# Optimization experiments

Hardware: AMD Instinct MI355X
Metric: run time of the kernel (lower is better)

Reference implementation:

```python
"""Two layers of a chunk-causal hybrid streaming-encoder trunk.

Each layer = (parallel-branch token-mixer sub-layer) then (squared-ReLU MLP sub-layer),
both with DeepNorm post-normalisation x <- LN(alpha*x + gate_c * sublayer(u)) and
adaLN conditioning (shift/scale/gate from the per-sequence vector c).
Token-mixer branches (all read the same modulated, normalised input u):
  A multi-scale causal pooling (windows 2/4/8/16, cumulative-sum form, minus token)
  B chunked attention over own chunk + 8 previous chunks with clipped relative bias
  C Conformer convolution module (GLU -> causal depthwise conv 31 -> LN -> swish)
Branches are projected to D_MODEL, merged with per-channel sigmoid gates, then one
output projection.
Inputs: x (BATCH, SEQ, D_MODEL), c (BATCH, D_MODEL), per-layer weights stacked on a
leading DEPTH axis. Output: (BATCH, SEQ, D_MODEL).
"""
import jax, jax.numpy as jnp
from jax import lax
import numpy as np

D_MODEL = 1024
BATCH = 8
SEQ = 4096
DEPTH = 2

CHUNK = 64
POOL_WINDOWS = (2, 4, 8, 16)
POOL_GROUP = 64
D_POOL = POOL_GROUP * len(POOL_WINDOWS)
N_HEADS = 8
HEAD_DIM = 64
D_ATTN = N_HEADS * HEAD_DIM
N_PREV_CHUNKS = 8
BAND = (N_PREV_CHUNKS + 1) * CHUNK
REL_CLIP = 128
N_REL = 2 * REL_CLIP + 1
D_CONV = 256
CONV_WIDTH = 31
D_FF = 4 * D_MODEL
N_BRANCH = 3
IN_SIZES = (D_POOL, D_ATTN, D_ATTN, D_ATTN, 2 * D_CONV, N_BRANCH * D_MODEL)
IN_SPLITS = tuple(int(v) for v in np.cumsum(IN_SIZES)[:-1])
D_IN = int(sum(IN_SIZES))
ALPHA = (2.0 * DEPTH) ** 0.25
BETA = (8.0 * DEPTH) ** -0.25
LN_EPS = 1e-5
NEG_INF = -1e30


def layer_norm(x, g=None, b=None):
    xf = x.astype(jnp.float32)
    mu = jnp.mean(xf, axis=-1, keepdims=True)
    var = jnp.mean(jnp.square(xf - mu), axis=-1, keepdims=True)
    y = (xf - mu) * lax.rsqrt(var + LN_EPS)
    if g is not None:
        y = y * g.astype(jnp.float32) + b.astype(jnp.float32)
    return y.astype(x.dtype)


def pool_mixer(a, w_pool, pool_scale):
    B, S, _ = a.shape
    t = jnp.arange(S)
    outs = []
    for gi, w in enumerate(POOL_WINDOWS):
        xg = a[..., gi * POOL_GROUP:(gi + 1) * POOL_GROUP].astype(jnp.float32)
        cs = jnp.cumsum(xg, axis=1)
        cs_lag = jnp.pad(cs, ((0, 0), (w, 0), (0, 0)))[:, :S]
        count = jnp.minimum(t + 1, w).astype(jnp.float32)[None, :, None]
        outs.append((cs - cs_lag) / count - xg)
    p = jnp.stack(outs, axis=2).astype(a.dtype)
    p = jnp.einsum('bsgc,gcd->bsgd', p, w_pool).reshape(B, S, D_POOL)
    return p * pool_scale


def chunk_attention(q, k, v, rel_bias):
    B, S, _ = q.shape
    nc = S // CHUNK
    q = q.reshape(B, nc, CHUNK, N_HEADS, HEAD_DIM) * (HEAD_DIM ** -0.5)
    pad = ((0, 0), (N_PREV_CHUNKS * CHUNK, 0), (0, 0))
    kc = jnp.pad(k, pad).reshape(B, nc + N_PREV_CHUNKS, CHUNK, N_HEADS, HEAD_DIM)
    vc = jnp.pad(v, pad).reshape(B, nc + N_PREV_CHUNKS, CHUNK, N_HEADS, HEAD_DIM)
    band_idx = jnp.arange(nc)[:, None] + jnp.arange(N_PREV_CHUNKS + 1)[None, :]
    kb = kc[:, band_idx].reshape(B, nc, BAND, N_HEADS, HEAD_DIM)
    vb = vc[:, band_idx].reshape(B, nc, BAND, N_HEADS, HEAD_DIM)
    s = jnp.einsum('bnqhd,bnkhd->bnhqk', q, kb).astype(jnp.float32)
    qi = jnp.arange(CHUNK)[:, None]
    kj = jnp.arange(BAND)[None, :]
    rel = jnp.clip(N_PREV_CHUNKS * CHUNK + qi - kj, -REL_CLIP, REL_CLIP) + REL_CLIP
    bias = rel_bias[:, rel].astype(jnp.float32)
    key_pos = jnp.arange(nc)[:, None] * CHUNK + kj - N_PREV_CHUNKS * CHUNK
    valid = (key_pos >= 0)[None, :, None, None, :]
    s = jnp.where(valid, s + bias[None, None], NEG_INF)
    p = jax.nn.softmax(s, axis=-1).astype(vb.dtype)
    o = jnp.einsum('bnhqk,bnkhd->bnqhd', p, vb)
    return o.reshape(B, S, D_ATTN)


def conv_module(cin, conv_w, conv_b, ln_g, ln_b):
    h = cin[..., :D_CONV] * jax.nn.sigmoid(cin[..., D_CONV:])
    h = jnp.pad(h, ((0, 0), (CONV_WIDTH - 1, 0), (0, 0)))
    h = lax.conv_general_dilated(h, conv_w[:, None, :].astype(h.dtype), window_strides=(1,),
                                 padding='VALID', dimension_numbers=('NWC', 'WIO', 'NWC'),
                                 feature_group_count=D_CONV) + conv_b
    return jax.nn.silu(layer_norm(h, ln_g, ln_b))


def setup_inputs(seed: int = 0) -> dict:
    key = jax.random.key(seed)
    ks = jax.random.split(key, 26)
    L, D = DEPTH, D_MODEL

    def nrm(k, shape, scale):
        return jax.random.normal(k, shape, jnp.float32) * scale

    return {
        'x': nrm(ks[0], (BATCH, SEQ, D), 1.0),
        'c': nrm(ks[1], (BATCH, D), 1.0),
        'w_ada': nrm(ks[2], (L, D, 6 * D), 0.5 * D ** -0.5),
        'b_ada': nrm(ks[3], (L, 6 * D), 0.02),
        'w_in': nrm(ks[4], (L, D, D_IN), D ** -0.5),
        'b_gate': nrm(ks[5], (L, N_BRANCH * D), 0.1),
        'w_pool': nrm(ks[6], (L, len(POOL_WINDOWS), POOL_GROUP, POOL_GROUP), POOL_GROUP ** -0.5),
        'pool_scale': 1.0 + nrm(ks[7], (L, D_POOL), 0.1),
        'rel_bias': nrm(ks[8], (L, N_HEADS, N_REL), 0.1),
        'conv_w': nrm(ks[9], (L, CONV_WIDTH, D_CONV), CONV_WIDTH ** -0.5),
        'conv_b': nrm(ks[10], (L, D_CONV), 0.02),
        'conv_ln_g': 1.0 + nrm(ks[11], (L, D_CONV), 0.05),
        'conv_ln_b': nrm(ks[12], (L, D_CONV), 0.02),
        'w_br_pool': nrm(ks[13], (L, D_POOL, D), BETA * D_POOL ** -0.5),
        'w_br_attn': nrm(ks[14], (L, D_ATTN, D), BETA * D_ATTN ** -0.5),
        'w_br_conv': nrm(ks[15], (L, D_CONV, D), BETA * D_CONV ** -0.5),
        'w_o': nrm(ks[16], (L, D, D), BETA * D ** -0.5),
        'ln_mix_g': 1.0 + nrm(ks[17], (L, D), 0.05),
        'ln_mix_b': nrm(ks[18], (L, D), 0.02),
        'w_ff1': nrm(ks[19], (L, D, D_FF), D ** -0.5),
        'b_ff1': nrm(ks[20], (L, D_FF), 0.02),
        'w_ff2': nrm(ks[21], (L, D_FF, D), BETA * D_FF ** -0.5),
        'b_ff2': nrm(ks[22], (L, D), 0.02),
        'ln_ff_g': 1.0 + nrm(ks[23], (L, D), 0.05),
        'ln_ff_b': nrm(ks[24], (L, D), 0.02),
    }


def reference(x, c, w_ada, b_ada, w_in, b_gate, w_pool, pool_scale, rel_bias, conv_w, conv_b,
              conv_ln_g, conv_ln_b, w_br_pool, w_br_attn, w_br_conv, w_o, ln_mix_g, ln_mix_b,
              w_ff1, b_ff1, w_ff2, b_ff2, ln_ff_g, ln_ff_b):
    B, S, _ = x.shape
    c_act = jax.nn.silu(c)
    for l in range(DEPTH):
        mod = (c_act @ w_ada[l] + b_ada[l])[:, None, :]
        sh_m, sc_m, g_m, sh_f, sc_f, g_f = jnp.split(mod, 6, axis=-1)

        u = layer_norm(x) * (1 + sc_m) + sh_m
        z = u @ w_in[l]
        z_pool, z_q, z_k, z_v, z_conv, z_gate = jnp.split(z, IN_SPLITS, axis=-1)
        y_pool = pool_mixer(z_pool, w_pool[l], pool_scale[l]) @ w_br_pool[l]
        y_attn = chunk_attention(z_q, z_k, z_v, rel_bias[l]) @ w_br_attn[l]
        y_conv = conv_module(z_conv, conv_w[l], conv_b[l], conv_ln_g[l], conv_ln_b[l]) @ w_br_conv[l]
        gates = jax.nn.sigmoid(z_gate + b_gate[l]).reshape(B, S, N_BRANCH, D_MODEL)
        merged = gates[:, :, 0] * y_pool + gates[:, :, 1] * y_attn + gates[:, :, 2] * y_conv
        mix_out = merged @ w_o[l]
        x = layer_norm(ALPHA * x + g_m * mix_out, ln_mix_g[l], ln_mix_b[l])

        u = layer_norm(x) * (1 + sc_f) + sh_f
        h = jnp.square(jax.nn.relu(u @ w_ff1[l] + b_ff1[l]))
        ff_out = h @ w_ff2[l] + b_ff2[l]
        x = layer_norm(ALPHA * x + g_f * ff_out, ln_ff_g[l], ln_ff_b[l])
    return x
```

## Files before the change

kernel.hip:

```cpp
#include <hip/hip_runtime.h>
#include <hip/hip_cooperative_groups.h>
#include <cstdio>
#include <cstdint>
namespace cg = cooperative_groups;

#ifndef MK_ONE_LAUNCH
#define MK_ONE_LAUNCH 1
#endif

#define LAS __attribute__((address_space(3)))
typedef unsigned short bf16_t;
typedef short bf16x8 __attribute__((ext_vector_type(8)));
typedef float f32x4 __attribute__((ext_vector_type(4)));
typedef float f32x16 __attribute__((ext_vector_type(16)));
typedef unsigned u32x4 __attribute__((ext_vector_type(4)));
typedef unsigned u32x2 __attribute__((ext_vector_type(2)));

constexpr int M = 32768, D = 1024, SEQ = 4096, DFF = 4096, DEPTH = 2;
constexpr int ZM_LD = 1792, ZG_LD = 3072;
constexpr int NWIN = 4864;
constexpr float ALPHA = 1.4142135623730951f;
constexpr float LN_EPS = 1e-5f;
constexpr float LOG2E = 1.4426950408889634f;
constexpr float QSCALE = 0.125f * LOG2E;
// ... 93 lines not shown
    PG8_WAIT_V(6); PG8_BAR;
    for (;;) {
        const bool has_next = S.next(ui + 1, nxt);
        const char* nA = has_next ? (const char*)g.A + (size_t)nxt.pm * tA : cA; const char* nB = has_next ? (const char*)g.Bt + (size_t)nxt.pn * tB : cB;
        for (int t = 0; t < nt; t += 2) {
            const bool last = (t == nt - 2);
            const char* a1 = cA + (size_t)(t + 1) * kstep;
            const char* a2 = last ? nA : cA + (size_t)(t + 2) * kstep; const char* b2 = last ? nB : cB + (size_t)(t + 2) * kstep;
            const char* a3 = a2 + kstep; const char* b3 = b2 + kstep;
            PG8_LDB(B0, 0, 0); PG8_LDB(B1, 0, 1); PG8_SCHED; PG8_LDA(At, 0, 0); PG8_STAGE(PG8_SA(1, 1), a1 + hA, voffA);
            PG8_WAIT_V(8); PG8_WAIT_L(0); PG8_BAR; PG8_MMA(0, 0, At, B0); PG8_MMA(0, 1, At, B1); PG8_BAR; PG8_SCHED;
            PG8_LDA(At, 0, 1); PG8_STAGE(PG8_SB(0, 0), b2, voffB); PG8_STAGE(PG8_SB(0, 1), b2 + hB, voffB); PG8_STAGE(PG8_SA(0, 0), a2, voffA);
            PG8_WAIT_V(8); PG8_WAIT_L(0); PG8_BAR; PG8_MMA(1, 0, At, B0); PG8_MMA(1, 1, At, B1); PG8_BAR; PG8_SCHED;
            PG8_LDB(B0, 1, 0); PG8_LDB(B1, 1, 1); PG8_SCHED; PG8_LDA(At, 1, 0); PG8_STAGE(PG8_SA(0, 1), a2 + hA, voffA);
            PG8_WAIT_V(8); PG8_WAIT_L(0); PG8_BAR; PG8_MMA(0, 0, At, B0); PG8_MMA(0, 1, At, B1); PG8_BAR; PG8_SCHED;
            PG8_LDA(At, 1, 1); PG8_STAGE(PG8_SB(1, 0), b3, voffB); PG8_STAGE(PG8_SB(1, 1), b3 + hB, voffB); PG8_STAGE(PG8_SA(1, 0), a3, voffA);
            PG8_WAIT_V(8); PG8_WAIT_L(0); PG8_BAR; PG8_MMA(1, 0, At, B0); PG8_MMA(1, 1, At, B1); PG8_BAR; PG8_SCHED;
        }
        if (wr == 0) PG8_BAR;
        E(acc, cur, wr, wc, fr, fq);
        if (!has_next) break;
#pragma unroll
        for (int a = 0; a < 2; ++a)
#pragma unroll
            for (int b = 0; b < 2; ++b)
#pragma unroll
                for (int m = 0; m < 4; ++m)
#pragma unroll
                    for (int n = 0; n < 2; ++n) acc[a][b][m][n] = (f32x4){0.f, 0.f, 0.f, 0.f};
        cur = nxt; cA = nA; cB = nB; ++ui;
        if (wr == 1) PG8_BAR;
    }
    PG8_WAIT_V(0);
    PG8_BAR;
#undef PG8_SA
#undef PG8_SB
#undef PG8_STAGE
#undef PG8_LDA
#undef PG8_LDB
#undef PG8_MMA
#undef PG8_WAIT_V
#undef PG8_WAIT_L
#undef PG8_BAR
#undef PG8_SCHED
}

struct EpiZ {
    static constexpr bool PERM = true;
    bf16_t* zm; bf16_t* zg; const float* bgate;
    __device__ __forceinline__ void operator()(const Acc& acc, const Unit& u, int wr, int wc, int fr, int fq) const {
        const int row0 = u.pm * BM + wr * 64 + fr;
        if (u.pn < 7) {
            const float sc = (u.pn == 1 || u.pn == 2) ? QSCALE : 1.f;
            const int col0 = u.pn * BM + wc * 32 + 8 * fq;
#pragma unroll
            for (int ai = 0; ai < 2; ++ai)
#pragma unroll
                for (int m = 0; m < 4; ++m) { bf16_t* rowp = zm + (size_t)(row0 + ai * HALF + m * 16) * ZM_LD + col0;
#pragma unroll
                    for (int bj = 0; bj < 2; ++bj) { const f32x4 v0 = acc[ai][bj][m][0] * sc, v1 = acc[ai][bj][m][1] * sc;
                        u32x4 w; w.x = cvt_pk_bf16(v0[0], v0[1]); w.y = cvt_pk_bf16(v0[2], v0[3]); w.z = cvt_pk_bf16(v1[0], v1[1]); w.w = cvt_pk_bf16(v1[2], v1[3]);
                        *(u32x4*)(rowp + bj * HALF) = w; } }
        } else {
            const int col0 = (u.pn - 7) * BM + wc * 32 + 8 * fq;
            f32x4 bv[2][2];
#pragma unroll
            for (int bj = 0; bj < 2; ++bj)
#pragma unroll
                for (int n = 0; n < 2; ++n) bv[bj][n] = *(const f32x4*)(bgate + col0 + bj * HALF + 4 * n);
#pragma unroll
            for (int ai = 0; ai < 2; ++ai)
#pragma unroll
                for (int m = 0; m < 4; ++m) { bf16_t* rowp = zg + (size_t)(row0 + ai * HALF + m * 16) * ZG_LD + col0;
#pragma unroll
                    for (int bj = 0; bj < 2; ++bj) { f32x4 v0 = acc[ai][bj][m][0] + bv[bj][0], v1 = acc[ai][bj][m][1] + bv[bj][1];
#pragma unroll
                        for (int e = 0; e < 4; ++e) { v0[e] = sigmoid_f(v0[e]); v1[e] = sigmoid_f(v1[e]); }
                        u32x4 w; w.x = cvt_pk_bf16(v0[0], v0[1]); w.y = cvt_pk_bf16(v0[2], v0[3]); w.z = cvt_pk_bf16(v1[0], v1[1]); w.w = cvt_pk_bf16(v1[2], v1[3]);
                        *(u32x4*)(rowp + bj * HALF) = w; } }
        }
    }
};
template <int ACT> struct EpiBf16 {
    static constexpr bool PERM = true;
    bf16_t* O; int ldc; const float* bias;
    __device__ __forceinline__ void operator()(const Acc& acc, const Unit& u, int wr, int wc, int fr, int fq) const {
        const int row0 = u.pm * BM + wr * 64 + fr, col0 = u.pn * BM + wc * 32 + 8 * fq;
        f32x4 bv[2][2];
#pragma unroll
        for (int bj = 0; bj < 2; ++bj)
#pragma unroll
            for (int n = 0; n < 2; ++n) bv[bj][n] = ACT ? *(const f32x4*)(bias + col0 + bj * HALF + 4 * n) : (f32x4){0.f, 0.f, 0.f, 0.f};
#pragma unroll
        for (int ai = 0; ai < 2; ++ai)
#pragma unroll
            for (int m = 0; m < 4; ++m) { bf16_t* rowp = O + (size_t)(row0 + ai * HALF + m * 16) * ldc + col0;
#pragma unroll
                for (int bj = 0; bj < 2; ++bj) { f32x4 v0 = acc[ai][bj][m][0] + bv[bj][0], v1 = acc[ai][bj][m][1] + bv[bj][1];
                    if (ACT) {
#pragma unroll
                        for (int e = 0; e < 4; ++e) { const float a = fmaxf(v0[e], 0.f), b = fmaxf(v1[e], 0.f); v0[e] = a * a; v1[e] = b * b; } }
                    u32x4 w; w.x = cvt_pk_bf16(v0[0], v0[1]); w.y = cvt_pk_bf16(v0[2], v0[3]); w.z = cvt_pk_bf16(v1[0], v1[1]); w.w = cvt_pk_bf16(v1[2], v1[3]);
                    *(u32x4*)(rowp + bj * HALF) = w; } }
    }
};
struct EpiGate {
    static constexpr bool PERM = true;
    bf16_t* mg; const bf16_t* zg; int first;
    __device__ __forceinline__ void operator()(const Acc& acc, const Unit& u, int wr, int wc, int fr, int fq) const {
        const int row0 = u.pm * BM + wr * 64 + fr, col0 = u.pn * BM + wc * 32 + 8 * fq;
#pragma unroll
        for (int ai = 0; ai < 2; ++ai)
#pragma unroll
            for (int m = 0; m < 4; ++m) { const size_t r = (size_t)(row0 + ai * HALF + m * 16);
#pragma unroll
                for (int bj = 0; bj < 2; ++bj) {
                    const u32x4 gv = *(const u32x4*)(zg + r * ZG_LD + col0 + bj * HALF);
                    bf16_t* mp = mg + r * D + col0 + bj * HALF;
                    u32x4 ov = (u32x4){0u, 0u, 0u, 0u}; if (!first) ov = *(const u32x4*)mp;
                    const f32x4 a0 = acc[ai][bj][m][0], a1 = acc[ai][bj][m][1];
                    u32x4 w;
                    w.x = cvt_pk_bf16(bf_lo(ov.x) + bf_lo(gv.x) * a0[0], bf_hi(ov.x) + bf_hi(gv.x) * a0[1]);
                    w.y = cvt_pk_bf16(bf_lo(ov.y) + bf_lo(gv.y) * a0[2], bf_hi(ov.y) + bf_hi(gv.y) * a0[3]);
                    w.z = cvt_pk_bf16(bf_lo(ov.z) + bf_lo(gv.z) * a1[0], bf_hi(ov.z) + bf_hi(gv.z) * a1[1]);
                    w.w = cvt_pk_bf16(bf_lo(ov.w) + bf_lo(gv.w) * a1[2], bf_hi(ov.w) + bf_hi(gv.w) * a1[3]);
                    *(u32x4*)mp = w; } }
    }
};
struct EpiRes {
    static constexpr bool PERM = false;
    const float* xin; float* out; const float* gvec; const float* bias;
    __device__ __forceinline__ void operator()(const Acc& acc, const Unit& u, int wr, int wc, int fr, int fq) const {
        const int row0 = u.pm * BM + wr * 64 + fr, col0 = u.pn * BM + wc * 32 + 4 * fq;
        const float* gp = gvec + (size_t)(u.pm >> 4) * 6144;
#pragma unroll
        for (int bj = 0; bj < 2; ++bj)
#pragma unroll
            for (int n = 0; n < 2; ++n) { const int col = col0 + bj * HALF + n * 16;
                const f32x4 gv = *(const f32x4*)(gp + col); const f32x4 bv = bias ? *(const f32x4*)(bias + col) : (f32x4){0.f, 0.f, 0.f, 0.f};
#pragma unroll
                for (int ai = 0; ai < 2; ++ai)
#pragma unroll
                    for (int m = 0; m < 4; ++m) { const size_t off = (size_t)(row0 + ai * HALF + m * 16) * D + col;
                        const f32x4 xv = *(const f32x4*)(xin + off);
                        *(f32x4*)(out + off) = xv * ALPHA + gv * (acc[ai][bj][m][n] + bv); } }
    }
};
}

struct Args { const float* in[25]; float* out; unsigned char* ws; int ph_lo, ph_hi; };
enum { I_X = 0, I_C, I_WADA, I_BADA, I_WIN, I_BGATE, I_WPOOL, I_PSCALE, I_RELB, I_CONVW, I_CONVB, I_CLNG, I_CLNB, I_WBP, I_WBA, I_WBC, I_WO, I_LMG, I_LMB, I_W1, I_B1, I_W2, I_B2, I_LFG, I_LFB };

__device__ __forceinline__ void tr_item(const float* W, int N, int k0, int n0, bf16_t* dst, int dK, LAS float* scr, int lane) {
#pragma unroll 8
    for (int i = 0; i < 32; ++i) { const int kk = 2 * i + (lane >> 5); scr[kk * 33 + (lane & 31)] = W[(size_t)(k0 + kk) * N + n0 + (lane & 31)]; }
    LDS_WAIT();
    const int c = lane & 7;
#pragma unroll
    for (int j = 0; j < 4; ++j) { const int n = (lane >> 3) + 8 * j; const LAS float* s = scr + (8 * c) * 33 + n;
        u32x4 o; o.x = f2bf(s[0 * 33]) | (f2bf(s[1 * 33]) << 16); o.y = f2bf(s[2 * 33]) | (f2bf(s[3 * 33]) << 16); o.z = f2bf(s[4 * 33]) | (f2bf(s[5 * 33]) << 16); o.w = f2bf(s[6 * 33]) | (f2bf(s[7 * 33]) << 16);
        *(u32x4*)(dst + (size_t)n * dK + 8 * c) = o; }
    LDS_WAIT();
}

template <int MODE>
__device__ __forceinline__ void ln_pass(const float* src, float* dst, bf16_t* u, const float* g, const float* bb, const float* modsc, const float* modsh, int gw, int ngw, int lane) {
    for (int row0 = gw * 16; row0 < M; row0 += ngw * 16) {
        const int batch = row0 >> 12;
        f32x4 gv[4], bv[4], scv[4], shv[4];
#pragma unroll
        for (int j = 0; j < 4; ++j) {
            if (MODE >= 1) { gv[j] = *(const f32x4*)(g + 4 * lane + 256 * j); bv[j] = *(const f32x4*)(bb + 4 * lane + 256 * j); }
            if (MODE != 2) { scv[j] = *(const f32x4*)(modsc + (size_t)batch * 6144 + 4 * lane + 256 * j) + 1.f; shv[j] = *(const f32x4*)(modsh + (size_t)batch * 6144 + 4 * lane + 256 * j); }
        }
        f32x4 nv[4];
#pragma unroll
        for (int j = 0; j < 4; ++j) nv[j] = *(const f32x4*)(src + (size_t)row0 * D + 4 * lane + 256 * j);
        for (int r = 0; r < 16; ++r) {
            const size_t off = (size_t)(row0 + r) * D + 4 * lane;
            f32x4 v[4];
#pragma unroll
            for (int j = 0; j < 4; ++j) v[j] = nv[j];
            if (r < 15) {
#pragma unroll
                for (int j = 0; j < 4; ++j) nv[j] = *(const f32x4*)(src + off + D + 256 * j);
            }
            float s = 0.f;
#pragma unroll
            for (int j = 0; j < 4; ++j) s += (v[j].x + v[j].y) + (v[j].z + v[j].w);
            float mean = wave_sum(s) * (1.f / D), s2 = 0.f;
#pragma unroll
            for (int j = 0; j < 4; ++j) { v[j] = v[j] - mean; s2 += (v[j].x * v[j].x + v[j].y * v[j].y) + (v[j].z * v[j].z + v[j].w * v[j].w); }
            float rstd = 1.f / sqrtf(wave_sum(s2) * (1.f / D) + LN_EPS);
            if (MODE >= 1) {
                s = 0.f;
#pragma unroll
                for (int j = 0; j < 4; ++j) { v[j] = v[j] * rstd * gv[j] + bv[j]; *(f32x4*)(dst + off + 256 * j) = v[j]; s += (v[j].x + v[j].y) + (v[j].z + v[j].w); }
                if (MODE == 1) {
                    mean = wave_sum(s) * (1.f / D); s2 = 0.f;
#pragma unroll
                    for (int j = 0; j < 4; ++j) { v[j] = v[j] - mean; s2 += (v[j].x * v[j].x + v[j].y * v[j].y) + (v[j].z * v[j].z + v[j].w * v[j].w); }
                    rstd = 1.f / sqrtf(wave_sum(s2) * (1.f / D) + LN_EPS);
                }
            }
            if (MODE != 2) {
#pragma unroll
                for (int j = 0; j < 4; ++j) { const f32x4 o = v[j] * rstd * scv[j] + shv[j]; u32x2 w; w.x = cvt_pk_bf16(o.x, o.y); w.y = cvt_pk_bf16(o.z, o.w); *(u32x2*)(u + off + 256 * j) = w; }
            }
        }
    }
}

__device__ __forceinline__ void attn_wave(const bf16_t* zm, const bf16_t* vt, bf16_t* bcat, const LAS float* rb  , int b, int n, int h, int qh, int lane) {
    const int r32 = lane & 31, hi = lane >> 5;
    const size_t tok0 = (size_t)b * SEQ + (size_t)n * 64;
    const bf16_t* qp = zm + (tok0 + qh * 32 + r32) * ZM_LD + 256 + h * 64 + hi * 8;
    bf16x8 qf[4];
#pragma unroll
    for (int d0 = 0; d0 < 4; ++d0) qf[d0] = *(const bf16x8*)(qp + d0 * 16);
    const int pi = (r32 & ~12) | ((r32 & 4) << 1) | ((r32 & 8) >> 1);
    float m_run = -1e30f, l_run = 0.f;
    f32x16 o[2];
#pragma unroll
    for (int r = 0; r < 16; ++r) { o[0][r] = 0.f; o[1][r] = 0.f; }
    const int qi = qh * 32 + r32;
    const int jlo = n < 8 ? 8 - n : 0;
    for (int j = jlo; j <= 8; ++j) {
        const int delta = 8 - j;
        const size_t kt0 = tok0 - (size_t)delta * 64;
        bf16x8 kf[2][4], vf[2][4];
#pragma unroll
        for (int kb = 0; kb < 2; ++kb) { const bf16_t* kp = zm + (kt0 + kb * 32 + pi) * ZM_LD + 768 + h * 64 + hi * 8;
#pragma unroll
            for (int d0 = 0; d0 < 4; ++d0) kf[kb][d0] = *(const bf16x8*)(kp + d0 * 16); }
#pragma unroll
        for (int db = 0; db < 2; ++db) { const bf16_t* vp = vt + (size_t)(h * 64 + db * 32 + r32) * M + kt0 + hi * 8;
#pragma unroll
            for (int c = 0; c < 4; ++c) vf[db][c] = *(const bf16x8*)(vp + c * 16); }
        f32x16 s[2];
#pragma unroll
        for (int kb = 0; kb < 2; ++kb) {
#pragma unroll
            for (int r = 0; r < 16; ++r) s[kb][r] = 0.f;
#pragma unroll
            for (int d0 = 0; d0 < 4; ++d0) s[kb] = __builtin_amdgcn_mfma_f32_32x32x16_bf16(kf[kb][d0], qf[d0], s[kb], 0, 0, 0);
        }
        if (delta >= 3) {
            const float cb = rb[256];
#pragma unroll
            for (int kb = 0; kb < 2; ++kb)
#pragma unroll
                for (int r = 0; r < 16; ++r) s[kb][r] += cb;
        } else {
            const int base = delta * 64 + qi - 8 * hi;
#pragma unroll
            for (int kb = 0; kb < 2; ++kb)
#pragma unroll
                for (int r = 0; r < 16; ++r) { int dd = base - (kb * 32 + 16 * (r >> 3) + (r & 7)); dd = dd > 128 ? 128 : dd; s[kb][r] += rb[dd + 128]; }
        }
        float mx = s[0][0];
#pragma unroll
        for (int kb = 0; kb < 2; ++kb)
#pragma unroll
            for (int r = 0; r < 16; ++r) mx = fmaxf(mx, s[kb][r]);
        mx = fmaxf(mx, __shfl_xor(mx, 32));
        const float m_new = fmaxf(m_run, mx);
        const float f = __builtin_amdgcn_exp2f(m_run - m_new);
        m_run = m_new;
        float ps = 0.f;
#pragma unroll
        for (int kb = 0; kb < 2; ++kb)
#pragma unroll
            for (int r = 0; r < 16; ++r) { s[kb][r] = __builtin_amdgcn_exp2f(s[kb][r] - m_new); ps += s[kb][r]; }
        l_run = l_run * f + ps;
#pragma unroll
        for (int r = 0; r < 16; ++r) { o[0][r] *= f; o[1][r] *= f; }
        bf16x8 pf[4];
#pragma unroll
        for (int c = 0; c < 4; ++c) { const int kb = c >> 1, s8 = (c & 1) * 8; u32x4 w;
            w.x = cvt_pk_bf16(s[kb][s8 + 0], s[kb][s8 + 1]); w.y = cvt_pk_bf16(s[kb][s8 + 2], s[kb][s8 + 3]); w.z = cvt_pk_bf16(s[kb][s8 + 4], s[kb][s8 + 5]); w.w = cvt_pk_bf16(s[kb][s8 + 6], s[kb][s8 + 7]);
            pf[c] = __builtin_bit_cast(bf16x8, w); }
#pragma unroll
        for (int db = 0; db < 2; ++db)
#pragma unroll
            for (int c = 0; c < 4; ++c) o[db] = __builtin_amdgcn_mfma_f32_32x32x16_bf16(vf[db][c], pf[c], o[db], 0, 0, 0);
    }
    const float l = l_run + __shfl_xor(l_run, 32);
    const float inv = 1.f / l;
    bf16_t* op = bcat + (tok0 + qh * 32 + r32) * D + 256 + h * 64 + 4 * hi;
#pragma unroll
    for (int db = 0; db < 2; ++db)
#pragma unroll
        for (int g4 = 0; g4 < 4; ++g4) { u32x2 w; w.x = cvt_pk_bf16(o[db][4 * g4 + 0] * inv, o[db][4 * g4 + 1] * inv); w.y = cvt_pk_bf16(o[db][4 * g4 + 2] * inv, o[db][4 * g4 + 3] * inv);
            *(u32x2*)(op + db * 32 + 8 * g4) = w; }
}


template <int W>
__device__ __forceinline__ void pool_item(const bf16_t* zm, bf16_t* ub, int r, int c0) {
    const int t = r & (SEQ - 1), cnt = (t + 1) < W ? (t + 1) : W;
    const bf16_t* p = zm + (size_t)r * ZM_LD + c0;
    u32x4 v[W];
#pragma unroll
    for (int i = 0; i < W; ++i) { v[i] = (u32x4){0u, 0u, 0u, 0u}; if (i < cnt) v[i] = *(const u32x4*)(p - (size_t)i * ZM_LD); }
    float s[8];
#pragma unroll
    for (int e = 0; e < 8; ++e) s[e] = 0.f;
#pragma unroll
    for (int i = 0; i < W; ++i) { s[0] += bf_lo(v[i].x); s[1] += bf_hi(v[i].x); s[2] += bf_lo(v[i].y); s[3] += bf_hi(v[i].y); s[4] += bf_lo(v[i].z); s[5] += bf_hi(v[i].z); s[6] += bf_lo(v[i].w); s[7] += bf_hi(v[i].w); }
    const float inv = 1.f / (float)cnt;
    u32x4 o; o.x = cvt_pk_bf16(s[0] * inv - bf_lo(v[0].x), s[1] * inv - bf_hi(v[0].x)); o.y = cvt_pk_bf16(s[2] * inv - bf_lo(v[0].y), s[3] * inv - bf_hi(v[0].y));
    o.z = cvt_pk_bf16(s[4] * inv - bf_lo(v[0].z), s[5] * inv - bf_hi(v[0].z)); o.w = cvt_pk_bf16(s[6] * inv - bf_lo(v[0].w), s[7] * inv - bf_hi(v[0].w));
    *(u32x4*)(ub + (size_t)r * D + c0) = o;
}

__device__ __forceinline__ void conv_unit(LAS unsigned char* lds, const bf16_t* zm, bf16_t* bcat, const float* cw, const float* cb, const float* lg, const float* lb, int unit, int tid, int wave, int lane) {
    LAS float* hbuf = (LAS float*)(lds + 16384);
    LAS float* obuf = (LAS float*)(lds + 16384 + 62 * 256 * 4);
    const int b = unit >> 7, t0 = (unit & 127) * 32;
    for (int it = tid; it < 62 * 32; it += 512) {
        const int i = it >> 5, c8 = (it & 31) * 8, t = t0 - 30 + i;
        f32x4 h0 = (f32x4){0.f, 0.f, 0.f, 0.f}, h1 = h0;
        if (t >= 0) {
            const bf16_t* p = zm + ((size_t)b * SEQ + t) * ZM_LD + 1280 + c8;
            const u32x4 av = *(const u32x4*)p, gv = *(const u32x4*)(p + 256);
            h0 = (f32x4){bf_lo(av.x) * sigmoid_f(bf_lo(gv.x)), bf_hi(av.x) * sigmoid_f(bf_hi(gv.x)), bf_lo(av.y) * sigmoid_f(bf_lo(gv.y)), bf_hi(av.y) * sigmoid_f(bf_hi(gv.y))};
            h1 = (f32x4){bf_lo(av.z) * sigmoid_f(bf_lo(gv.z)), bf_hi(av.z) * sigmoid_f(bf_hi(gv.z)), bf_lo(av.w) * sigmoid_f(bf_lo(gv.w)), bf_hi(av.w) * sigmoid_f(bf_hi(gv.w))};
        }
        *(LAS f32x4*)(hbuf + i * 256 + c8) = h0; *(LAS f32x4*)(hbuf + i * 256 + c8 + 4) = h1;
    }
    __syncthreads();
    {
        const int c = tid & 255, th = tid >> 8;
        float w[31];
#pragma unroll
        for (int j = 0; j < 31; ++j) w[j] = cw[j * 256 + c];
        float acc[16]; const float bias = cb[c];
#pragma unroll
        for (int tt = 0; tt < 16; ++tt) acc[tt] = bias;
#pragma unroll
        for (int i = 0; i < 46; ++i) { const float hv = hbuf[(th * 16 + i) * 256 + c];
#pragma unroll
            for (int tt = 0; tt < 16; ++tt) { if (i - tt >= 0 && i - tt <= 30) acc[tt] += hv * w[i - tt]; } }
#pragma unroll
        for (int tt = 0; tt < 16; ++tt) obuf[(th * 16 + tt) * 256 + c] = acc[tt];
    }
    __syncthreads();
    {
        const f32x4 g4 = *(const f32x4*)(lg + 4 * lane), b4 = *(const f32x4*)(lb + 4 * lane);
#pragma unroll
        for (int k = 0; k < 4; ++k) { const int tok = wave * 4 + k;
            f32x4 v = *(const LAS f32x4*)(obuf + tok * 256 + 4 * lane);
            const float mean = wave_sum((v.x + v.y) + (v.z + v.w)) * (1.f / 256.f);
            v = v - mean;
            const float var = wave_sum((v.x * v.x + v.y * v.y) + (v.z * v.z + v.w * v.w)) * (1.f / 256.f);
            const float rstd = 1.f / sqrtf(var + LN_EPS);
            f32x4 y = v * rstd * g4 + b4;
#pragma unroll
            for (int e = 0; e < 4; ++e) y[e] = y[e] * sigmoid_f(y[e]);
            u32x2 wv; wv.x = cvt_pk_bf16(y.x, y.y); wv.y = cvt_pk_bf16(y.z, y.w);
            *(u32x2*)(bcat + ((size_t)b * SEQ + t0 + tok) * D + 768 + 4 * lane) = wv; }
    }
    __syncthreads();
}

__global__ void __launch_bounds__(512, 2) fwd(Args a) {
    extern __shared__ __attribute__((aligned(16))) unsigned char lds_raw[];
    LAS unsigned char* lds = (LAS unsigned char*)lds_raw;
    cg::grid_group grid = cg::this_grid();
    const int ph_lo = a.ph_lo, ph_hi = a.ph_hi;

    for (int ph = ph_lo; ph < ph_hi; ++ph) {
        if (ph > ph_lo) grid.sync();
        const __attribute__((address_space(4))) Args* ap = (const __attribute__((address_space(4))) Args*)__builtin_amdgcn_kernarg_segment_ptr();
        asm volatile("" : "+s"(ap));
        int tid = threadIdx.x; asm volatile("" : "+v"(tid));
        const int lane = tid & 63, wave = __builtin_amdgcn_readfirstlane(tid >> 6);
        const int G = gridDim.x, bx = blockIdx.x;
        const int vcu = (G % 8 == 0) ? (bx % 8) * (G / 8) + bx / 8 : bx;
        const int gw = vcu * 8 + wave, ngw = G * 8;
#define AIN(k) (ap->in[k])
        unsigned char* ws = ap->ws;
        float* mod = (float*)(ws + WS_MOD);
        bf16_t* UB = (bf16_t*)(ws + WS_UB); bf16_t* ZM = (bf16_t*)(ws + WS_ZM); bf16_t* VT = (bf16_t*)(ws + WS_VT); bf16_t* ZG = (bf16_t*)(ws + WS_ZG);
        bf16_t* HB = (bf16_t*)(ws + WS_H); bf16_t* MG = (bf16_t*)(ws + WS_MG);
        float* outp = ap->out;
        if (ph == 0) {
            LAS float* cact = (LAS float*)(lds + 98304);
            for (int i = tid; i < 8 * D; i += 512) { const float cv = AIN(I_C)[i]; cact[i] = cv * sigmoid_f(cv); }
            __syncthreads();
            LAS float* part = (LAS float*)(lds + 131072);
            for (int it = bx; it < 192; it += G) {
                const int l = it / 96, j = (it % 96) * 64 + lane;
                const float* W = AIN(I_WADA) + (size_t)l * D * 6144 + (size_t)(wave * 128) * 6144 + j;
                float acc[8];
#pragma unroll
                for (int b = 0; b < 8; ++b) acc[b] = 0.f;
                for (int k = 0; k < 128; k += 16) {
                    float wv[16];
#pragma unroll
                    for (int u = 0; u < 16; ++u) wv[u] = W[(size_t)(k + u) * 6144];
#pragma unroll
                    for (int b = 0; b < 8; ++b) {
#pragma unroll
                        for (int q = 0; q < 4; ++q) { const f32x4 c0 = *(const LAS f32x4*)(cact + b * D + wave * 128 + k + 4 * q);
                            acc[b] += (c0.x * wv[4 * q] + c0.y * wv[4 * q + 1]) + (c0.z * wv[4 * q + 2] + c0.w * wv[4 * q + 3]); } }
                }
#pragma unroll
                for (int b = 0; b < 8; ++b) part[(wave * 8 + b) * 64 + lane] = acc[b];
                __syncthreads();
                { float s = AIN(I_BADA)[l * 6144 + j];
#pragma unroll
                  for (int w = 0; w < 8; ++w) s += part[(w * 8 + wave) * 64 + lane];
                  mod[(size_t)(l * 8 + wave) * 6144 + j] = s; }
                __syncthreads();
            }
            LAS float* scr = (LAS float*)(lds + wave * 8704);
            constexpr int PER_L = 7680 + 128;
            for (int it = gw; it < DEPTH * PER_L; it += ngw) {
                const int l = it / PER_L; int r = it % PER_L;
                unsigned char* wl = ws + WS_W + (size_t)l * WS_WL;
                if (r < 2688) { const int k0 = (r / 168) * 64, n0 = (r % 168) * 32;
                    bf16_t* dst = (n0 >= 1280 && n0 < 1792) ? (bf16_t*)(wl + W_V) + (size_t)(n0 - 1280) * D + k0 : (bf16_t*)(wl + W_IN) + (size_t)(n0 >= 1792 ? n0 - 512 : n0) * D + k0;
                    tr_item(AIN(I_WIN) + (size_t)l * D * 5376, 5376, k0, n0, dst, D, scr, lane); continue; } r -= 2688;
                if (r < 256) { const int k0 = (r / 32) * 64, n0 = (r % 32) * 32; tr_item(AIN(I_WBA) + (size_t)l * 512 * D, D, k0, n0, (bf16_t*)(wl + W_BA) + (size_t)n0 * 512 + k0, 512, scr, lane); continue; } r -= 256;
                if (r < 128) { const int k0 = (r / 32) * 64, n0 = (r % 32) * 32; tr_item(AIN(I_WBC) + (size_t)l * 256 * D, D, k0, n0, (bf16_t*)(wl + W_BC) + (size_t)n0 * 256 + k0, 256, scr, lane); continue; } r -= 128;
                if (r < 512) { const int k0 = (r / 32) * 64, n0 = (r % 32) * 32; tr_item(AIN(I_WO) + (size_t)l * D * D, D, k0, n0, (bf16_t*)(wl + W_O) + (size_t)n0 * D + k0, D, scr, lane); continue; } r -= 512;
                if (r < 2048) { const int k0 = (r / 128) * 64, n0 = (r % 128) * 32; tr_item(AIN(I_W1) + (size_t)l * D * DFF, DFF, k0, n0, (bf16_t*)(wl + W_1) + (size_t)n0 * D + k0, D, scr, lane); continue; } r -= 2048;
                if (r < 2048) { const int k0 = (r / 32) * 64, n0 = (r % 32) * 32; tr_item(AIN(I_W2) + (size_t)l * DFF * D, D, k0, n0, (bf16_t*)(wl + W_2) + (size_t)n0 * DFF + k0, DFF, scr, lane); continue; } r -= 2048;
                {
                    const int g = r >> 5, n0 = (r & 31) * 32;
                    const float* ps = AIN(I_PSCALE) + l * 256 + g * 64; const float* wb = AIN(I_WBP) + (size_t)l * 256 * D + (size_t)(g * 64) * D + n0;
#pragma unroll 8
                    for (int i = 0; i < 32; ++i) { const int d = 2 * i + (lane >> 5), n = lane & 31; scr[n * 68 + d] = ps[d] * wb[(size_t)d * D + n]; }
                    LDS_WAIT();
                    f32x4 wpr[16]; const float* wp = AIN(I_WPOOL) + ((size_t)(l * 4 + g) * 64 + lane) * 64;
#pragma unroll
                    for (int q = 0; q < 16; ++q) wpr[q] = *(const f32x4*)(wp + 4 * q);
                    bf16_t* dst = (bf16_t*)(wl + W_BP) + (size_t)n0 * 256 + g * 64 + lane;
                    for (int n = 0; n < 32; ++n) { float acc = 0.f;
#pragma unroll
                        for (int q = 0; q < 16; ++q) { const f32x4 sv = *(const LAS f32x4*)(scr + n * 68 + 4 * q); acc += (wpr[q].x * sv.x + wpr[q].y * sv.y) + (wpr[q].z * sv.z + wpr[q].w * sv.w); }
                        dst[(size_t)n * 256] = (bf16_t)f2bf(acc); }
                    LDS_WAIT();
                }
            }
            __syncthreads();
        } else if (ph == 1) {
            ln_pass<0>(AIN(I_X), nullptr, UB, nullptr, nullptr, mod + 1 * D, mod + 0 * D, gw, ngw, lane);
        } else {
            const int l = (ph - 2) >> 3, sp = (ph - 2) & 7;
            unsigned char* wl = ws + WS_W + (size_t)l * WS_WL;
            const float* modl = mod + (size_t)l * 8 * 6144;
            if (sp == 0) {
                { pg8::Gemm g{UB, (const bf16_t*)(wl + W_IN), M, NWIN, D, D, D}; pg8::StaticOrder S; S.init(M, NWIN, G, bx);
                  pg8::EpiZ E{ZM, ZG, AIN(I_BGATE) + l * 3072};
                  pg8::gemm_phase(lds, tid, g, S, E); }
                { pg8::Gemm g{(const bf16_t*)(wl + W_V), UB, 512, M, D, D, D}; pg8::StaticOrder S; S.init(512, M, G, bx);
                  pg8::EpiBf16<0> E{VT, M, nullptr};
                  pg8::gemm_phase(lds, tid, g, S, E); }
            } else if (sp == 1) {
                LAS float* rbl = (LAS float*)lds;
                for (int i = tid; i < 8 * 257; i += 512) { const int h = i / 257, k = i % 257; rbl[h * 264 + k] = AIN(I_RELB)[(size_t)l * 8 * 257 + i] * LOG2E; }
                __syncthreads();
                for (int unit = vcu; unit < 512; unit += G) { const int b = unit >> 6, n = unit & 63;
                    attn_wave(ZM, VT, UB, rbl + wave * 264, b, n, wave, 0, lane);
                    attn_wave(ZM, VT, UB, rbl + wave * 264, b, n, wave, 1, lane); }
                for (int it = gw; it < (M / 8) * 4; it += ngw) {
                    const int gi = it & 3, r = (it >> 2) * 8 + (lane >> 3), c0 = gi * 64 + (lane & 7) * 8;
                    if (gi == 0) pool_item<2>(ZM, UB, r, c0); else if (gi == 1) pool_item<4>(ZM, UB, r, c0); else if (gi == 2) pool_item<8>(ZM, UB, r, c0); else pool_item<16>(ZM, UB, r, c0);
                }
                for (int unit = vcu; unit < 1024; unit += G)
                    conv_unit(lds, ZM, UB, AIN(I_CONVW) + l * 31 * 256, AIN(I_CONVB) + l * 256, AIN(I_CLNG) + l * 256, AIN(I_CLNB) + l * 256, unit, tid, wave, lane);
            } else if (sp == 2) {
                for (int br = 0; br < 3; ++br) {
                    const int K = br == 1 ? 512 : 256, aoff = br == 0 ? 0 : (br == 1 ? 256 : 768);
                    const bf16_t* Bt = (const bf16_t*)(wl + (br == 0 ? W_BP : (br == 1 ? W_BA : W_BC)));
                    pg8::Gemm g{UB + aoff, Bt, M, D, K, D, K}; pg8::StaticOrder S; S.init(M, D, G, bx);
                    pg8::EpiGate E{MG, ZG + br * D, br == 0};
                    pg8::gemm_phase(lds, tid, g, S, E);
                }
            } else if (sp == 3 || sp == 6) {
                const bool ff = (sp == 6);
                pg8::Gemm g{ff ? HB : MG, (const bf16_t*)(wl + (ff ? W_2 : W_O)), M, D, ff ? DFF : D, ff ? DFF : D, ff ? DFF : D}; pg8::StaticOrder S; S.init(M, D, G, bx);
                pg8::EpiRes E{(!ff && l == 0) ? AIN(I_X) : outp, outp, modl + (ff ? 5 : 2) * D, ff ? AIN(I_B2) + l * D : nullptr};
                pg8::gemm_phase(lds, tid, g, S, E);
            } else if (sp == 4) {
                ln_pass<1>(outp, outp, UB, AIN(I_LMG) + l * D, AIN(I_LMB) + l * D, modl + 4 * D, modl + 3 * D, gw, ngw, lane);
            } else if (sp == 5) {
                pg8::Gemm g{UB, (const bf16_t*)(wl + W_1), M, DFF, D, D, D}; pg8::StaticOrder S; S.init(M, DFF, G, bx);
                pg8::EpiBf16<1> E{HB, DFF, AIN(I_B1) + l * DFF};
                pg8::gemm_phase(lds, tid, g, S, E);
            } else {
                if (l + 1 < DEPTH) ln_pass<1>(outp, outp, UB, AIN(I_LFG) + l * D, AIN(I_LFB) + l * D, modl + 8 * 6144 + 1 * D, modl + 8 * 6144 + 0 * D, gw, ngw, lane);
                else ln_pass<2>(outp, outp, nullptr, AIN(I_LFG) + l * D, AIN(I_LFB) + l * D, nullptr, nullptr, gw, ngw, lane);
            }
        }
    }
}

extern "C" void kernel_launch(void* const* d_in, const int* in_sizes, int n_in, void* d_out, int out_size, void* d_ws, size_t ws_size, hipStream_t stream) {
    static int grid = 0;
    if (grid == 0) {
        if (n_in != 25 || in_sizes[0] != M * D || out_size != M * D || ws_size < WS_END) {
            fprintf(stderr, "kernel_launch: unexpected shapes: n_in %d in0 %d out %d ws %zu (need %zu); nothing launched\n", n_in, n_in > 0 ? in_sizes[0] : -1, out_size, ws_size, (size_t)WS_END); grid = -1; return; }
        int dev = 0, cus = 0, per_cu = 0;
        if (hipGetDevice(&dev) != hipSuccess || hipDeviceGetAttribute(&cus, hipDeviceAttributeMultiprocessorCount, dev) != hipSuccess) { grid = -1; return; }
        if (hipFuncSetAttribute((const void*)fwd, hipFuncAttributeMaxDynamicSharedMemorySize, LDS_BYTES) != hipSuccess) { fprintf(stderr, "kernel_launch: hipFuncSetAttribute failed\n"); grid = -1; return; }
        if (hipOccupancyMaxActiveBlocksPerMultiprocessor(&per_cu, (const void*)fwd, 512, LDS_BYTES) != hipSuccess || per_cu < 1) { fprintf(stderr, "kernel_launch: occupancy query says %d blocks per CU\n", per_cu); (void)hipGetLastError(); grid = -1; return; }
        grid = cus;
    }
    if (grid < 0) return;
    Args a{};
    for (int i = 0; i < 25; ++i) a.in[i] = (const float*)d_in[i];
    a.out = (float*)d_out; a.ws = (unsigned char*)d_ws;
#if MK_ONE_LAUNCH
    a.ph_lo = 0; a.ph_hi = NPH;
    void* args[] = {&a};
    hipError_t e = hipLaunchCooperativeKernel((const void*)fwd, dim3(grid), dim3(512), args, LDS_BYTES, stream);
    if (e != hipSuccess) fprintf(stderr, "cooperative launch failed: %s (grid %d)\n", hipGetErrorString(e), grid);
#else
    for (int ph = 0; ph < NPH; ++ph) { a.ph_lo = ph; a.ph_hi = ph + 1; hipLaunchKernelGGL(fwd, dim3(grid), dim3(512), LDS_BYTES, stream, a); }
#endif
}
```

Baseline: 3.423 ms.

## Stage attention K/V through LDS with async DMA and share across query halves

```diff
diff --git a/kernel.hip b/kernel.hip
--- a/kernel.hip
+++ b/kernel.hip
@@ -269,8 +269,11 @@
 enum { I_X = 0, I_C, I_WADA, I_BADA, I_WIN, I_BGATE, I_WPOOL, I_PSCALE, I_RELB, I_CONVW, I_CONVB, I_CLNG, I_CLNB, I_WBP, I_WBA, I_WBC, I_WO, I_LMG, I_LMB, I_W1, I_B1, I_W2, I_B2, I_LFG, I_LFB };
 
 __device__ __forceinline__ void tr_item(const float* W, int N, int k0, int n0, bf16_t* dst, int dK, LAS float* scr, int lane) {
-#pragma unroll 8
-    for (int i = 0; i < 32; ++i) { const int kk = 2 * i + (lane >> 5); scr[kk * 33 + (lane & 31)] = W[(size_t)(k0 + kk) * N + n0 + (lane & 31)]; }
+    float tv[32];
+#pragma unroll
+    for (int i = 0; i < 32; ++i) tv[i] = W[(size_t)(k0 + 2 * i + (lane >> 5)) * N + n0 + (lane & 31)];
+#pragma unroll
+    for (int i = 0; i < 32; ++i) scr[(2 * i + (lane >> 5)) * 33 + (lane & 31)] = tv[i];
     LDS_WAIT();
     const int c = lane & 7;
 #pragma unroll
@@ -290,17 +293,17 @@
             if (MODE >= 1) { gv[j] = *(const f32x4*)(g + 4 * lane + 256 * j); bv[j] = *(const f32x4*)(bb + 4 * lane + 256 * j); }
             if (MODE != 2) { scv[j] = *(const f32x4*)(modsc + (size_t)batch * 6144 + 4 * lane + 256 * j) + 1.f; shv[j] = *(const f32x4*)(modsh + (size_t)batch * 6144 + 4 * lane + 256 * j); }
         }
-        f32x4 nv[4];
-#pragma unroll
-        for (int j = 0; j < 4; ++j) nv[j] = *(const f32x4*)(src + (size_t)row0 * D + 4 * lane + 256 * j);
+        f32x4 nv[4], nw[4];
+#pragma unroll
+        for (int j = 0; j < 4; ++j) { nv[j] = *(const f32x4*)(src + (size_t)row0 * D + 4 * lane + 256 * j); nw[j] = *(const f32x4*)(src + (size_t)(row0 + 1) * D + 4 * lane + 256 * j); }
         for (int r = 0; r < 16; ++r) {
             const size_t off = (size_t)(row0 + r) * D + 4 * lane;
             f32x4 v[4];
 #pragma unroll
-            for (int j = 0; j < 4; ++j) v[j] = nv[j];
-            if (r < 15) {
-#pragma unroll
-                for (int j = 0; j < 4; ++j) nv[j] = *(const f32x4*)(src + off + D + 256 * j);
+            for (int j = 0; j < 4; ++j) { v[j] = nv[j]; nv[j] = nw[j]; }
+            if (r < 14) {
+#pragma unroll
+                for (int j = 0; j < 4; ++j) nw[j] = *(const f32x4*)(src + off + 2 * D + 256 * j);
             }
             float s = 0.f;
 #pragma unroll
@@ -342,18 +345,25 @@
     for (int r = 0; r < 16; ++r) { o[0][r] = 0.f; o[1][r] = 0.f; }
     const int qi = qh * 32 + r32;
     const int jlo = n < 8 ? 8 - n : 0;
+    bf16x8 kf[2][4];
+    {   const size_t kt0 = tok0 - (size_t)(8 - jlo) * 64;
+#pragma unroll
+        for (int kb = 0; kb < 2; ++kb) { const bf16_t* kp = zm + (kt0 + kb * 32 + pi) * ZM_LD + 768 + h * 64 + hi * 8;
+#pragma unroll
+            for (int d0 = 0; d0 < 4; ++d0) kf[kb][d0] = *(const bf16x8*)(kp + d0 * 16); } }
     for (int j = jlo; j <= 8; ++j) {
         const int delta = 8 - j;
         const size_t kt0 = tok0 - (size_t)delta * 64;
-        bf16x8 kf[2][4], vf[2][4];
-#pragma unroll
-        for (int kb = 0; kb < 2; ++kb) { const bf16_t* kp = zm + (kt0 + kb * 32 + pi) * ZM_LD + 768 + h * 64 + hi * 8;
-#pragma unroll
-            for (int d0 = 0; d0 < 4; ++d0) kf[kb][d0] = *(const bf16x8*)(kp + d0 * 16); }
+        bf16x8 vf[2][4], kn[2][4];
 #pragma unroll
         for (int db = 0; db < 2; ++db) { const bf16_t* vp = vt + (size_t)(h * 64 + db * 32 + r32) * M + kt0 + hi * 8;
 #pragma unroll
             for (int c = 0; c < 4; ++c) vf[db][c] = *(const bf16x8*)(vp + c * 16); }
+        {   const size_t kt1 = kt0 + (j < 8 ? 64 : 0);
+#pragma unroll
+            for (int kb = 0; kb < 2; ++kb) { const bf16_t* kp = zm + (kt1 + kb * 32 + pi) * ZM_LD + 768 + h * 64 + hi * 8;
+#pragma unroll
+                for (int d0 = 0; d0 < 4; ++d0) kn[kb][d0] = *(const bf16x8*)(kp + d0 * 16); } }
         f32x16 s[2];
 #pragma unroll
         for (int kb = 0; kb < 2; ++kb) {
@@ -401,6 +411,10 @@
         for (int db = 0; db < 2; ++db)
 #pragma unroll
             for (int c = 0; c < 4; ++c) o[db] = __builtin_amdgcn_mfma_f32_32x32x16_bf16(vf[db][c], pf[c], o[db], 0, 0, 0);
+#pragma unroll
+        for (int kb = 0; kb < 2; ++kb)
+#pragma unroll
+            for (int d0 = 0; d0 < 4; ++d0) kf[kb][d0] = kn[kb][d0];
     }
     const float l = l_run + __shfl_xor(l_run, 32);
     const float inv = 1.f / l;
@@ -412,6 +426,103 @@
             *(u32x2*)(op + db * 32 + 8 * g4) = w; }
 }
 
+
+__device__ __forceinline__ void attn_wave2(const bf16_t* zm, const bf16_t* vt, bf16_t* bcat, const LAS float* rb, LAS unsigned char* wl, int b, int n, int h, int lane) {
+    const int r32 = lane & 31, hi = lane >> 5;
+    const size_t tok0 = (size_t)b * SEQ + (size_t)n * 64;
+    bf16x8 qf[2][4];
+#pragma unroll
+    for (int qh = 0; qh < 2; ++qh)
+#pragma unroll
+        for (int d0 = 0; d0 < 4; ++d0) qf[qh][d0] = *(const bf16x8*)(zm + (tok0 + qh * 32 + r32) * ZM_LD + 256 + h * 64 + hi * 8 + d0 * 16);
+    const int drow = lane >> 3, dch = (lane & 7) ^ drow;
+    const bf16_t* ksrc = zm + (size_t)((drow & 3) + ((drow >> 2) << 3)) * ZM_LD + 768 + h * 64 + dch * 8;
+    const bf16_t* vsrc = vt + (size_t)(h * 64 + drow) * M + dch * 8;
+    const int kfo = r32 * 128, sw = r32 & 7;
+    float m_run[2] = {-1e30f, -1e30f}, l_run[2] = {0.f, 0.f};
+    f32x16 o[2][2];
+#pragma unroll
+    for (int r = 0; r < 16; ++r) { o[0][0][r] = 0.f; o[0][1][r] = 0.f; o[1][0][r] = 0.f; o[1][1][r] = 0.f; }
+    const int jlo = n < 8 ? 8 - n : 0;
+#define ATT_DMA_K(kt) do { _Pragma("unroll") for (int _i = 0; _i < 8; ++_i) __builtin_amdgcn_global_load_lds((const unsigned*)(ksrc + ((kt) + (size_t)(((_i & 1) << 2) + (((_i >> 1) & 1) << 4) + ((_i >> 2) << 5))) * ZM_LD), (LAS unsigned*)(wl + _i * 1024), 16, 0, 0); } while (0)
+#define ATT_DMA_V(kt) do { _Pragma("unroll") for (int _i = 0; _i < 8; ++_i) __builtin_amdgcn_global_load_lds((const unsigned*)(vsrc + (size_t)(8 * _i) * M + (kt)), (LAS unsigned*)(wl + 8192 + _i * 1024), 16, 0, 0); } while (0)
+    { const size_t kt0 = tok0 - (size_t)(8 - jlo) * 64; ATT_DMA_K(kt0); ATT_DMA_V(kt0); }
+    for (int j = jlo; j <= 8; ++j) {
+        const int delta = 8 - j; const bool last = (j == 8);
+        const size_t kt0 = tok0 - (size_t)delta * 64;
+        asm volatile("s_waitcnt vmcnt(8)" ::: "memory");
+        bf16x8 pf[2][4];
+#pragma unroll
+        for (int qh = 0; qh < 2; ++qh) {
+            f32x16 s[2];
+#pragma unroll
+            for (int kb = 0; kb < 2; ++kb) {
+#pragma unroll
+                for (int r = 0; r < 16; ++r) s[kb][r] = 0.f;
+#pragma unroll
+                for (int d0 = 0; d0 < 4; ++d0) { const bf16x8 kfr = *(const LAS bf16x8*)(wl + kb * 4096 + kfo + (((2 * d0 + hi) ^ sw) * 16));
+                    s[kb] = __builtin_amdgcn_mfma_f32_32x32x16_bf16(kfr, qf[qh][d0], s[kb], 0, 0, 0); }
+            }
+            if (qh == 1 && !last) { asm volatile("s_waitcnt lgkmcnt(0)" ::: "memory"); ATT_DMA_K(kt0 + 64); }
+            const int qi = qh * 32 + r32;
+            if (delta >= 3) {
+                const float cb = rb[256];
+#pragma unroll
+                for (int kb = 0; kb < 2; ++kb)
+#pragma unroll
+                    for (int r = 0; r < 16; ++r) s[kb][r] += cb;
+            } else {
+                const int base = delta * 64 + qi - 8 * hi;
+#pragma unroll
+                for (int kb = 0; kb < 2; ++kb)
+#pragma unroll
+                    for (int r = 0; r < 16; ++r) { int dd = base - (kb * 32 + 16 * (r >> 3) + (r & 7)); dd = dd > 128 ? 128 : dd; s[kb][r] += rb[dd + 128]; }
+            }
+            float mx = s[0][0];
+#pragma unroll
+            for (int kb = 0; kb < 2; ++kb)
+#pragma unroll
+                for (int r = 0; r < 16; ++r) mx = fmaxf(mx, s[kb][r]);
+            mx = fmaxf(mx, __shfl_xor(mx, 32));
+            const float m_new = fmaxf(m_run[qh], mx);
+            const float f = __builtin_amdgcn_exp2f(m_run[qh] - m_new);
+            m_run[qh] = m_new;
+            float ps = 0.f;
+#pragma unroll
+            for (int kb = 0; kb < 2; ++kb)
+#pragma unroll
+                for (int r = 0; r < 16; ++r) { s[kb][r] = __builtin_amdgcn_exp2f(s[kb][r] - m_new); ps += s[kb][r]; }
+            l_run[qh] = l_run[qh] * f + ps;
+#pragma unroll
+            for (int r = 0; r < 16; ++r) { o[qh][0][r] *= f; o[qh][1][r] *= f; }
+#pragma unroll
+            for (int c = 0; c < 4; ++c) { const int kb = c >> 1, s8 = (c & 1) * 8; u32x4 w;
+                w.x = cvt_pk_bf16(s[kb][s8 + 0], s[kb][s8 + 1]); w.y = cvt_pk_bf16(s[kb][s8 + 2], s[kb][s8 + 3]); w.z = cvt_pk_bf16(s[kb][s8 + 4], s[kb][s8 + 5]); w.w = cvt_pk_bf16(s[kb][s8 + 6], s[kb][s8 + 7]);
+                pf[qh][c] = __builtin_bit_cast(bf16x8, w); }
+        }
+        if (!last) asm volatile("s_waitcnt vmcnt(8)" ::: "memory"); else asm volatile("s_waitcnt vmcnt(0)" ::: "memory");
+#pragma unroll
+        for (int db = 0; db < 2; ++db)
+#pragma unroll
+            for (int c = 0; c < 4; ++c) { const bf16x8 vfr = *(const LAS bf16x8*)(wl + 8192 + db * 4096 + kfo + (((2 * c + hi) ^ sw) * 16));
+                o[0][db] = __builtin_amdgcn_mfma_f32_32x32x16_bf16(vfr, pf[0][c], o[0][db], 0, 0, 0);
+                o[1][db] = __builtin_amdgcn_mfma_f32_32x32x16_bf16(vfr, pf[1][c], o[1][db], 0, 0, 0); }
+        if (!last) { asm volatile("s_waitcnt lgkmcnt(0)" ::: "memory"); ATT_DMA_V(kt0 + 64); }
+    }
+#undef ATT_DMA_K
+#undef ATT_DMA_V
+#pragma unroll
+    for (int qh = 0; qh < 2; ++qh) {
+        const float l = l_run[qh] + __shfl_xor(l_run[qh], 32);
+        const float inv = 1.f / l;
+        bf16_t* op = bcat + (tok0 + qh * 32 + r32) * D + 256 + h * 64 + 4 * hi;
+#pragma unroll
+        for (int db = 0; db < 2; ++db)
+#pragma unroll
+            for (int g4 = 0; g4 < 4; ++g4) { u32x2 w; w.x = cvt_pk_bf16(o[qh][db][4 * g4 + 0] * inv, o[qh][db][4 * g4 + 1] * inv); w.y = cvt_pk_bf16(o[qh][db][4 * g4 + 2] * inv, o[qh][db][4 * g4 + 3] * inv);
+                *(u32x2*)(op + db * 32 + 8 * g4) = w; }
+    }
+}
 
 template <int W>
 __device__ __forceinline__ void pool_item(const bf16_t* zm, bf16_t* ub, int r, int c0) {
@@ -581,12 +692,12 @@
                 for (int i = tid; i < 8 * 257; i += 512) { const int h = i / 257, k = i % 257; rbl[h * 264 + k] = AIN(I_RELB)[(size_t)l * 8 * 257 + i] * LOG2E; }
                 __syncthreads();
                 for (int unit = vcu; unit < 512; unit += G) { const int b = unit >> 6, n = unit & 63;
-                    attn_wave(ZM, VT, UB, rbl + wave * 264, b, n, wave, 0, lane);
-                    attn_wave(ZM, VT, UB, rbl + wave * 264, b, n, wave, 1, lane); }
+                    attn_wave2(ZM, VT, UB, rbl + wave * 264, lds + 16384 + wave * 16384, b, n, wave, lane); }
                 for (int it = gw; it < (M / 8) * 4; it += ngw) {
                     const int gi = it & 3, r = (it >> 2) * 8 + (lane >> 3), c0 = gi * 64 + (lane & 7) * 8;
                     if (gi == 0) pool_item<2>(ZM, UB, r, c0); else if (gi == 1) pool_item<4>(ZM, UB, r, c0); else if (gi == 2) pool_item<8>(ZM, UB, r, c0); else pool_item<16>(ZM, UB, r, c0);
                 }
+                __syncthreads();
                 for (int unit = vcu; unit < 1024; unit += G)
                     conv_unit(lds, ZM, UB, AIN(I_CONVW) + l * 31 * 256, AIN(I_CONVB) + l * 256, AIN(I_CLNG) + l * 256, AIN(I_CLNB) + l * 256, unit, tid, wave, lane);
             } else if (sp == 2) {
```

New measurement: 3.254 ms. 1.05x faster.
